# Kernel optimization log

Hardware: AMD Instinct MI355X
Metric: run time of the kernel (lower is better)

## Reference

```python
import jax
import jax.numpy as jnp
from jax import lax

D_MODEL = 1024
BATCH = 2
SEQ = 16384
DEPTH = 2

GRID_W = 64
CTX_LEN = 256
Q_BLOCK = 128
WINDOW = 128
ROPE_BASE = 10000.0
EPS = 1e-6
NEG_INF = -1e30

MLA_HEADS = 8
MLA_NOPE = 64
MLA_ROPE = 32
MLA_V = 64
MLA_Q_RANK = 256
MLA_KV_RANK = 256

GQA_HEADS = 8
GQA_KV_HEADS = 2
GQA_DIM = 64

WIN_HEADS = 8
WIN_KV_HEADS = 2
WIN_DIM = 64

CONV_CH = 512
CONV_K = 3

AB_MIX = MLA_HEADS * MLA_V + GQA_HEADS * GQA_DIM
AB_SPLIT = (MLA_Q_RANK, MLA_KV_RANK, MLA_ROPE,
            GQA_HEADS * GQA_DIM, GQA_KV_HEADS * GQA_DIM, GQA_KV_HEADS * GQA_DIM,
            AB_MIX)
AB_IN = sum(AB_SPLIT)
CD_MIX = WIN_HEADS * WIN_DIM + CONV_CH
CD_SPLIT = (WIN_HEADS * WIN_DIM, WIN_KV_HEADS * WIN_DIM, WIN_KV_HEADS * WIN_DIM,
            CONV_CH, CONV_CH, CONV_CH, CD_MIX)
CD_IN = sum(CD_SPLIT)


def rmsnorm(x, gain=None):
    xf = x.astype(jnp.float32)
    y = xf * lax.rsqrt(jnp.mean(xf * xf, axis=-1, keepdims=True) + EPS)
    if gain is not None:
        y = y * gain.astype(jnp.float32)
    return y.astype(x.dtype)


def adaln(x, mod):
    shift, scale, gate = jnp.split(mod, 3, axis=-1)
    return rmsnorm(x) * (1.0 + scale) + shift, gate


def split_cols(t, sizes):
    out, off = [], 0
    for n in sizes:
        out.append(t[..., off:off + n])
        off += n
    return out


def grid_positions(n):
    rows = n // GRID_W
    row = jnp.repeat(jnp.arange(rows, dtype=jnp.float32), GRID_W)
    col = jnp.tile(jnp.arange(GRID_W, dtype=jnp.float32), rows)
    return row, col


def rope_1d(x, pos):
    half = x.shape[-1] // 2
    inv = ROPE_BASE ** (-jnp.arange(half, dtype=jnp.float32) / half)
    ang = pos[:, None] * inv[None, :]
    cos = jnp.cos(ang)[:, None, :].astype(x.dtype)
    sin = jnp.sin(ang)[:, None, :].astype(x.dtype)
    x1, x2 = x[..., :half], x[..., half:]
    return jnp.concatenate([x1 * cos - x2 * sin, x2 * cos + x1 * sin], axis=-1)


def axial_rope(x, row, col):
    half = x.shape[-1] // 2
    return jnp.concatenate([rope_1d(x[..., :half], row), rope_1d(x[..., half:], col)], axis=-1)


def rope_tail(x, rot_dim, row, col):
    return jnp.concatenate([x[..., :-rot_dim], axial_rope(x[..., -rot_dim:], row, col)], axis=-1)


def ctx_attention(q, k, v, sink=None):
    b, l, h, d = q.shape
    hk = k.shape[2]
    g = h // hk
    qg = q.reshape(b, l, hk, g, d)
    s = jnp.einsum('bqkgd,bnkd->bkgqn', qg, k, preferred_element_type=jnp.float32) * (d ** -0.5)
    if sink is not None:
        sk = jnp.broadcast_to(sink.reshape(hk, g).astype(jnp.float32)[None, :, :, None, None], (b, hk, g, l, 1))
        p = jax.nn.softmax(jnp.concatenate([s, sk], axis=-1), axis=-1)[..., :l]
    else:
        p = jax.nn.softmax(s, axis=-1)
    o = jnp.einsum('bkgqn,bnkd->bqkgd', p.astype(v.dtype), v)
    return o.reshape(b, l, h, v.shape[-1])


def joint_dense_attention(q, k, v, kc, vc):
    b, s, h, d = q.shape
    hk = k.shape[2]
    g = h // hk
    nb = s // Q_BLOCK
    kk = jnp.concatenate([kc, k], axis=1)
    vv = jnp.concatenate([vc, v], axis=1)
    qb = jnp.moveaxis(q.reshape(b, nb, Q_BLOCK, hk, g, d), 1, 0)

    def block(qi):
        sc = jnp.einsum('bqkgd,bnkd->bkgqn', qi, kk, preferred_element_type=jnp.float32) * (d ** -0.5)
        p = jax.nn.softmax(sc, axis=-1)
        return jnp.einsum('bkgqn,bnkd->bqkgd', p.astype(vv.dtype), vv)

    o = lax.map(block, qb)
    return jnp.moveaxis(o, 0, 1).reshape(b, s, h, v.shape[-1])


def joint_window_attention(q, k, v, kc, vc, sink):
    b, s, h, d = q.shape
    hk = k.shape[2]
    g = h // hk
    nb = s // Q_BLOCK
    l = kc.shape[1]
    pad = ((0, 0), (Q_BLOCK, Q_BLOCK), (0, 0), (0, 0))
    kp, vp = jnp.pad(k, pad), jnp.pad(v, pad)

    def bands(t):
        return jnp.concatenate(
            [t[:, j * Q_BLOCK: j * Q_BLOCK + s].reshape(b, nb, Q_BLOCK, hk, t.shape[-1]) for j in range(3)], axis=2)

    kb = jnp.moveaxis(bands(kp), 1, 0)
    vb = jnp.moveaxis(bands(vp), 1, 0)
    qb = jnp.moveaxis(q.reshape(b, nb, Q_BLOCK, hk, g, d), 1, 0)
    blk = jnp.arange(nb)[:, None, None] * Q_BLOCK
    qpos = blk + jnp.arange(Q_BLOCK)[None, :, None]
    kpos = blk - Q_BLOCK + jnp.arange(3 * Q_BLOCK)[None, None, :]
    mask = (jnp.abs(qpos - kpos) <= WINDOW) & (kpos >= 0) & (kpos < s)
    sink_l = sink.reshape(hk, g).astype(jnp.float32)
    scale = d ** -0.5

    def block(args):
        qi, ki, vi, mi = args
        s_loc = jnp.einsum('bqkgd,bmkd->bkgqm', qi, ki, preferred_element_type=jnp.float32) * scale
        s_loc = jnp.where(mi[None, None, None], s_loc, NEG_INF)
        s_ctx = jnp.einsum('bqkgd,blkd->bkgql', qi, kc, preferred_element_type=jnp.float32) * scale
        s_snk = jnp.broadcast_to(sink_l[None, :, :, None, None], (b, hk, g, Q_BLOCK, 1))
        p = jax.nn.softmax(jnp.concatenate([s_ctx, s_loc, s_snk], axis=-1), axis=-1)
        return (jnp.einsum('bkgql,blkd->bqkgd', p[..., :l].astype(vc.dtype), vc)
                + jnp.einsum('bkgqm,bmkd->bqkgd', p[..., l:l + 3 * Q_BLOCK].astype(vi.dtype), vi))

    o = lax.map(block, (qb, kb, vb, mask))
    return jnp.moveaxis(o, 0, 1).reshape(b, s, h, v.shape[-1])


def short_conv(u, w):
    ch = u.shape[-1]
    return lax.conv_general_dilated(u, w[:, None, :].astype(u.dtype), window_strides=(1,),
                                    padding=((CONV_K // 2, CONV_K // 2),),
                                    dimension_numbers=('NWC', 'WIO', 'NWC'), feature_group_count=ch)


def heads_ab(pp, cq_gain, ckv_gain, w_uq, w_ukv, q_gain, k_gain, qg_gain, kg_gain):
    cq, ckv, kr, gq, gk, gv, gate = split_cols(pp, AB_SPLIT)
    lead = pp.shape[:-1]
    qa = (rmsnorm(cq, cq_gain) @ w_uq).reshape(lead + (MLA_HEADS, MLA_NOPE + MLA_ROPE))
    kv = (rmsnorm(ckv, ckv_gain) @ w_ukv).reshape(lead + (MLA_HEADS, MLA_NOPE + MLA_V))
    kr_h = jnp.broadcast_to(kr[..., None, :], lead + (MLA_HEADS, MLA_ROPE))
    ka = jnp.concatenate([kv[..., :MLA_NOPE], kr_h], axis=-1)
    va = kv[..., MLA_NOPE:]
    qb = rmsnorm(gq.reshape(lead + (GQA_HEADS, GQA_DIM)), qg_gain)
    kb = rmsnorm(gk.reshape(lead + (GQA_KV_HEADS, GQA_DIM)), kg_gain)
    vb = gv.reshape(lead + (GQA_KV_HEADS, GQA_DIM))
    return rmsnorm(qa, q_gain), rmsnorm(ka, k_gain), va, qb, kb, vb, gate


def ab_layer(x, xc, mod, mod_c, w_in, w_out, cq_gain, ckv_gain, w_uq, w_ukv, q_gain, k_gain,
             qg_gain, kg_gain, row, col, update_ctx):
    b, s, _ = x.shape
    h, gate = adaln(x, mod)
    hc, gate_c = adaln(xc, mod_c)
    wts = (cq_gain, ckv_gain, w_uq, w_ukv, q_gain, k_gain, qg_gain, kg_gain)
    qa, ka, va, qb, kb, vb, g = heads_ab(h @ w_in, *wts)
    qac, kac, vac, qbc, kbc, vbc, gc = heads_ab(hc @ w_in, *wts)
    qa, ka = rope_tail(qa, MLA_ROPE, row, col), rope_tail(ka, MLA_ROPE, row, col)
    qb, kb = axial_rope(qb, row, col), axial_rope(kb, row, col)
    oa = joint_dense_attention(qa, ka, va, kac, vac).reshape(b, s, -1)
    ob = joint_dense_attention(qb, kb, vb, kbc, vbc).reshape(b, s, -1)
    mix = jnp.concatenate([oa, ob], axis=-1) * jax.nn.silu(g)
    x = x + gate * (mix @ w_out)
    if update_ctx:
        l = xc.shape[1]
        oac = ctx_attention(qac, kac, vac).reshape(b, l, -1)
        obc = ctx_attention(qbc, kbc, vbc).reshape(b, l, -1)
        mixc = jnp.concatenate([oac, obc], axis=-1) * jax.nn.silu(gc)
        xc = xc + gate_c * (mixc @ w_out)
    return x, xc


def heads_cd(pp, q_gain, k_gain):
    pq, pk, pv, gb, gcc, gh, gate = split_cols(pp, CD_SPLIT)
    lead = pp.shape[:-1]
    q = rmsnorm(pq.reshape(lead + (WIN_HEADS, WIN_DIM)), q_gain)
    k = rmsnorm(pk.reshape(lead + (WIN_KV_HEADS, WIN_DIM)), k_gain)
    v = pv.reshape(lead + (WIN_KV_HEADS, WIN_DIM))
    return q, k, v, gb, gcc, gh, gate


def cd_layer(x, xc, mod, mod_c, w_in, w_out, q_gain, k_gain, sink, conv_w, row, col, update_ctx):
    b, s, _ = x.shape
    h, gate = adaln(x, mod)
    hc, gate_c = adaln(xc, mod_c)
    q, k, v, gb, gcv, gh, g = heads_cd(h @ w_in, q_gain, k_gain)
    qc, kc, vc, gbc, gcvc, ghc, gc = heads_cd(hc @ w_in, q_gain, k_gain)
    q, k = axial_rope(q, row, col), axial_rope(k, row, col)
    oc = joint_window_attention(q, k, v, kc, vc, sink).reshape(b, s, -1)
    od = gb * short_conv(gcv * gh, conv_w)
    mix = jnp.concatenate([oc, od], axis=-1) * jax.nn.silu(g)
    x = x + gate * (mix @ w_out)
    if update_ctx:
        l = xc.shape[1]
        occ = ctx_attention(qc, kc, vc, sink).reshape(b, l, -1)
        odc = gbc * short_conv(gcvc * ghc, conv_w)
        mixc = jnp.concatenate([occ, odc], axis=-1) * jax.nn.silu(gc)
        xc = xc + gate_c * (mixc @ w_out)
    return x, xc


def setup_inputs(seed: int = 0) -> dict:
    key = jax.random.key(seed)
    ks = iter(jax.random.split(key, 32))
    f32 = jnp.float32
    n_ab = (DEPTH + 1) // 2
    n_cd = DEPTH // 2

    def nrm(shape, scale):
        return jax.random.normal(next(ks), shape, f32) * scale

    def gain(shape):
        return 1.0 + 0.1 * jax.random.normal(next(ks), shape, f32)

    return {
        'x': nrm((BATCH, SEQ, D_MODEL), 1.0),
        'c': nrm((BATCH, D_MODEL), 1.0),
        'ctx': nrm((BATCH, CTX_LEN, D_MODEL), 1.0),
        'c_ctx': nrm((D_MODEL,), 1.0),
        'mod_w': nrm((DEPTH, D_MODEL, 3 * D_MODEL), D_MODEL ** -0.5),
        'mod_b': nrm((DEPTH, 3 * D_MODEL), 0.02),
        'ab_w_in': nrm((n_ab, D_MODEL, AB_IN), D_MODEL ** -0.5),
        'ab_w_out': nrm((n_ab, AB_MIX, D_MODEL), AB_MIX ** -0.5),
        'mla_cq_gain': gain((n_ab, MLA_Q_RANK)),
        'mla_ckv_gain': gain((n_ab, MLA_KV_RANK)),
        'mla_w_uq': nrm((n_ab, MLA_Q_RANK, MLA_HEADS * (MLA_NOPE + MLA_ROPE)), MLA_Q_RANK ** -0.5),
        'mla_w_ukv': nrm((n_ab, MLA_KV_RANK, MLA_HEADS * (MLA_NOPE + MLA_V)), MLA_KV_RANK ** -0.5),
        'mla_q_gain': gain((n_ab, MLA_NOPE + MLA_ROPE)),
        'mla_k_gain': gain((n_ab, MLA_NOPE + MLA_ROPE)),
        'gqa_q_gain': gain((n_ab, GQA_DIM)),
        'gqa_k_gain': gain((n_ab, GQA_DIM)),
        'cd_w_in': nrm((n_cd, D_MODEL, CD_IN), D_MODEL ** -0.5),
        'cd_w_out': nrm((n_cd, CD_MIX, D_MODEL), CD_MIX ** -0.5),
        'win_q_gain': gain((n_cd, WIN_DIM)),
        'win_k_gain': gain((n_cd, WIN_DIM)),
        'win_sink': nrm((n_cd, WIN_HEADS), 0.5),
        'conv_w': nrm((n_cd, CONV_K, CONV_CH), CONV_K ** -0.5),
    }


def reference(x, c, ctx, c_ctx, mod_w, mod_b, ab_w_in, ab_w_out, mla_cq_gain, mla_ckv_gain,
              mla_w_uq, mla_w_ukv, mla_q_gain, mla_k_gain, gqa_q_gain, gqa_k_gain,
              cd_w_in, cd_w_out, win_q_gain, win_k_gain, win_sink, conv_w):
    n = x.shape[1]
    row, col = grid_positions(n)
    sc = jax.nn.silu(c)
    scc = jax.nn.silu(c_ctx)
    xc = ctx
# ... rest of the reference not shown
```

## Files before the change

kernel.hip:

```cpp
#include <hip/hip_runtime.h>
#include <hip/hip_cooperative_groups.h>
#include <cstdio>
#include <cstdint>
namespace cg = cooperative_groups;

typedef unsigned short u16;
using bf16x8 = __attribute__((ext_vector_type(8))) short;
using s16x4  = __attribute__((ext_vector_type(4))) short;
using f32x16 = __attribute__((ext_vector_type(16))) float;
using u32x4  = __attribute__((ext_vector_type(4))) unsigned;
using u32x2  = __attribute__((ext_vector_type(2))) unsigned;

constexpr int NB = 2, SEQ = 16384, DM = 1024, CL = 256;
constexpr int NLAT = NB * SEQ;
constexpr int NROW = NLAT + NB * CL;
constexpr int KVLEN = CL + SEQ;
constexpr int KV2LEN = KVLEN + 128;
constexpr int LD_AB = 2432, LD_CD = 3328;
constexpr float EPS = 1e-6f;
constexpr float QS_A = 0.14724461f;
constexpr float QS_B = 0.18033688f;
constexpr float LOG2E = 1.4426950408889634f;

constexpr size_t OFF_MODV      = 0;
constexpr size_t OFF_WT_IN_AB  = 73728;
constexpr size_t OFF_WT_OUT_AB = OFF_WT_IN_AB + (size_t)LD_AB * 1024 * 2;
constexpr size_t OFF_WT_UQ     = OFF_WT_OUT_AB + (size_t)1024 * 1024 * 2;
constexpr size_t OFF_WT_UKV    = OFF_WT_UQ + (size_t)768 * 256 * 2;
constexpr size_t OFF_WT_IN_CD  = OFF_WT_UKV + (size_t)1024 * 256 * 2;
constexpr size_t OFF_WT_OUT_CD = OFF_WT_IN_CD + (size_t)3328 * 1024 * 2;
constexpr size_t OFF_XC1       = OFF_WT_OUT_CD + (size_t)1024 * 1024 * 2;
constexpr size_t OFF_H         = OFF_XC1 + (size_t)512 * 1024 * 4;
constexpr size_t OFF_PP        = OFF_H + (size_t)NROW * 1024 * 2;
constexpr size_t OFF_QA        = OFF_PP + (size_t)NROW * 3328 * 2;
constexpr size_t OFF_QCA       = OFF_QA + (size_t)NB * 8 * SEQ * 96 * 2;
constexpr size_t OFF_KA        = OFF_QCA + (size_t)NB * 8 * CL * 96 * 2;
constexpr size_t OFF_VA        = OFF_KA + (size_t)NB * 8 * KVLEN * 96 * 2;
constexpr size_t OFF_QB        = OFF_VA + (size_t)NB * 8 * KVLEN * 64 * 2;
constexpr size_t OFF_QCB       = OFF_QB + (size_t)NB * 8 * SEQ * 64 * 2;
constexpr size_t OFF_KB        = OFF_QCB + (size_t)NB * 8 * CL * 64 * 2;
constexpr size_t OFF_VB        = OFF_KB + (size_t)NB * 2 * KVLEN * 64 * 2;
constexpr size_t OFF_END       = OFF_VB + (size_t)NB * 2 * KVLEN * 64 * 2;
constexpr size_t OFF_Q2        = OFF_QA;
constexpr size_t OFF_K2        = OFF_Q2 + (size_t)NB * 8 * SEQ * 64 * 2;
constexpr size_t OFF_V2        = OFF_K2 + (size_t)NB * 2 * KV2LEN * 64 * 2;
constexpr size_t OFF_X1B       = OFF_QA + ((size_t)64 << 20);
static_assert(OFF_V2 + (size_t)NB * 2 * KV2LEN * 64 * 2 <= OFF_X1B && OFF_X1B + (size_t)NLAT * 1024 * 2 <= OFF_END, "x1 alias");
static_assert(OFF_V2 + (size_t)NB * 2 * KV2LEN * 64 * 2 <= OFF_END, "alias overflow");

constexpr int LDS_BYTES = 147456;
#ifndef MULTI_LAUNCH
#define MULTI_LAUNCH 0
#endif

struct Params {
  const float *x, *c, *ctx, *c_ctx, *mod_w, *mod_b, *ab_w_in, *ab_w_out, *cq_gain, *ckv_gain, *w_uq, *w_ukv,
      *q_gain, *k_gain, *gq_gain, *gk_gain, *cd_w_in, *cd_w_out, *win_q_gain, *win_k_gain, *win_sink, *conv_w;
  float* out;
  char* ws;
  int ph_lo, ph_hi;
};

#define SBAR() __builtin_amdgcn_sched_barrier(0)
__device__ __forceinline__ int crow(int r, int hi) { return (r & 3) + 8 * (r >> 2) + 4 * hi; }
typedef float f32x2_t __attribute__((ext_vector_type(2)));
typedef __bf16 bf16x2_t __attribute__((ext_vector_type(2)));
__device__ __forceinline__ unsigned cvtpk(float lo, float hi) { f32x2_t v = {lo, hi}; bf16x2_t b = __builtin_convertvector(v, bf16x2_t); return __builtin_bit_cast(unsigned, b); }
__device__ __forceinline__ u16 f2bf(float x) { return (u16)(cvtpk(x, 0.f) & 0xffffu); }
__device__ __forceinline__ float bf2f(u16 x) { return __uint_as_float(((unsigned)x) << 16); }
__device__ __forceinline__ float bflo(unsigned w) { return __uint_as_float(w << 16); }
__device__ __forceinline__ float bfhi(unsigned w) { return __uint_as_float(w & 0xffff0000u); }
__device__ __forceinline__ float wave_sum(float v) {
#pragma unroll
  for (int o = 32; o >= 1; o >>= 1) v += __shfl_xor(v, o);
  return v;
}
__device__ __forceinline__ int opaque_tid() { int t = threadIdx.x; asm volatile("" : "+v"(t)); return t; }
__device__ __forceinline__ float vmaxabs(const float* g, int n) { float m = 0.f; for (int i = 0; i < n; ++i) m = fmaxf(m, fabsf(g[i])); return m; }
__device__ __forceinline__ float silu_f(float g) { return g / (1.f + __expf(-g)); }


__device__ __forceinline__ void gbar(unsigned* cnt, unsigned target) {
  asm volatile("s_waitcnt vmcnt(0)" ::: "memory");
  __syncthreads();
  if (threadIdx.x == 0) {
    __builtin_amdgcn_fence(__ATOMIC_RELEASE, "agent");
    asm volatile("s_waitcnt vmcnt(0)" ::: "memory");
    __hip_atomic_fetch_add(cnt, 1u, __ATOMIC_RELAXED, __HIP_MEMORY_SCOPE_AGENT);
    unsigned sp = 0;
    while (__hip_atomic_load(cnt, __ATOMIC_RELAXED, __HIP_MEMORY_SCOPE_AGENT) < target) { __builtin_amdgcn_s_sleep(1); if (++sp > (1u << 24)) break; }
    __builtin_amdgcn_fence(__ATOMIC_ACQUIRE, "agent");
    asm volatile("s_waitcnt vmcnt(0)" ::: "memory");
  }
  __syncthreads();
}

__device__ void mod_unit(const Params& p, int u, char* lds) {
  const int tid = opaque_tid();
  const int layer = u / 96, n0 = (u % 96) * 32, col = tid & 31, ks = tid >> 5;
  const float* W = p.mod_w + (size_t)layer * 1024 * 3072 + n0 + col;
  float a0 = 0, a1 = 0, a2 = 0;
  for (int k = ks * 64; k < ks * 64 + 64; ++k) {
    float w = W[(size_t)k * 3072];
    a0 += silu_f(p.c[k]) * w; a1 += silu_f(p.c[1024 + k]) * w; a2 += silu_f(p.c_ctx[k]) * w;
  }
  float* red = (float*)lds;
  red[(0 * 16 + ks) * 32 + col] = a0; red[(1 * 16 + ks) * 32 + col] = a1; red[(2 * 16 + ks) * 32 + col] = a2;
  __syncthreads();
  if (tid < 96) {
    int w = tid >> 5, cc = tid & 31; float s = 0;
    for (int i = 0; i < 16; ++i) s += red[(w * 16 + i) * 32 + cc];
    float* modv = (float*)(p.ws + OFF_MODV);
    modv[(layer * 3 + w) * 3072 + n0 + cc] = s + p.mod_b[layer * 3072 + n0 + cc];
  }
  __syncthreads();
}

__device__ void transpose_unit(const Params& p, int u, char* lds) {
  const float* src; const float* gain = nullptr; int K, N; u16* dst; int ul;
  if (u < 608)       { ul = u;        src = p.ab_w_in;  K = 1024; N = 2336; dst = (u16*)(p.ws + OFF_WT_IN_AB); }
  else if (u < 864)  { ul = u - 608;  src = p.ab_w_out; K = 1024; N = 1024; dst = (u16*)(p.ws + OFF_WT_OUT_AB); }
  else if (u < 912)  { ul = u - 864;  src = p.w_uq;     K = 256;  N = 768;  dst = (u16*)(p.ws + OFF_WT_UQ); gain = p.cq_gain; }
  else if (u < 976)  { ul = u - 912;  src = p.w_ukv;    K = 256;  N = 1024; dst = (u16*)(p.ws + OFF_WT_UKV); gain = p.ckv_gain; }
  else if (u < 1808) { ul = u - 976;  src = p.cd_w_in;  K = 1024; N = 3328; dst = (u16*)(p.ws + OFF_WT_IN_CD); }
  else               { ul = u - 1808; src = p.cd_w_out; K = 1024; N = 1024; dst = (u16*)(p.ws + OFF_WT_OUT_CD); }
  const int nkt = K / 64, kt = ul % nkt, nt = ul / nkt, k0 = kt * 64, n0 = nt * 64, tid = opaque_tid();
  float* tile = (float*)lds;
#pragma unroll
  for (int e = 0; e < 8; ++e) {
    int i = (tid >> 6) + 8 * e, j = tid & 63, n = n0 + j;
    float v = (n < N) ? src[(size_t)(k0 + i) * N + n] : 0.f;
    if (gain) v *= gain[k0 + i];
    tile[i * 65 + j] = v;
  }
  __syncthreads();
#pragma unroll
  for (int e = 0; e < 8; ++e) {
    int i2 = (tid >> 6) + 8 * e, j2 = tid & 63;
    dst[(size_t)(n0 + i2) * K + k0 + j2] = f2bf(tile[j2 * 65 + i2]);
  }
  __syncthreads();
}

__device__ void adaln_phase(const float* xlat, const u16* xlat_bf, const float* xctx, const float* modl, u16* H) {
  const int tid = opaque_tid(), lane = tid & 63, gw = blockIdx.x * 8 + (tid >> 6), nw = gridDim.x * 8;
  for (int r = gw; r < NROW; r += nw) {
    if (xlat_bf != nullptr && r < NLAT) {
      const float* m = modl + (r >> 14) * 3072;
      u32x4 w[2]; float f[16]; float ss = 0;
#pragma unroll
      for (int i = 0; i < 2; ++i) w[i] = *(const u32x4*)(xlat_bf + (size_t)r * 1024 + 8 * (lane + 64 * i));
#pragma unroll
      for (int i = 0; i < 2; ++i)
#pragma unroll
        for (int e = 0; e < 4; ++e) { f[i * 8 + 2 * e] = bflo(w[i][e]); f[i * 8 + 2 * e + 1] = bfhi(w[i][e]); }
#pragma unroll
      for (int e = 0; e < 16; ++e) ss += f[e] * f[e];
      ss = wave_sum(ss);
      const float rstd = rsqrtf(ss * (1.f / 1024) + EPS);
#pragma unroll
      for (int i = 0; i < 2; ++i) {
        const int c = 8 * (lane + 64 * i);
        const float4 sh0 = *(const float4*)(m + c), sh1 = *(const float4*)(m + c + 4), sc0 = *(const float4*)(m + 1024 + c), sc1 = *(const float4*)(m + 1024 + c + 4);
        const float shv[8] = {sh0.x, sh0.y, sh0.z, sh0.w, sh1.x, sh1.y, sh1.z, sh1.w}, scv[8] = {sc0.x, sc0.y, sc0.z, sc0.w, sc1.x, sc1.y, sc1.z, sc1.w};
        float y[8];
#pragma unroll
        for (int e = 0; e < 8; ++e) y[e] = f[i * 8 + e] * rstd * (1.f + scv[e]) + shv[e];
        const u32x4 o = {cvtpk(y[0], y[1]), cvtpk(y[2], y[3]), cvtpk(y[4], y[5]), cvtpk(y[6], y[7])};
        *(u32x4*)(H + (size_t)r * 1024 + c) = o;
      }
      continue;
    }
    const float* src = r < NLAT ? xlat + (size_t)r * 1024 : xctx + (size_t)(r - NLAT) * 1024;
    const float* m = modl + (r < NLAT ? (r >> 14) : 2) * 3072;
    float4 v[4]; float ss = 0;
#pragma unroll
    for (int i = 0; i < 4; ++i) { v[i] = ((const float4*)src)[lane + 64 * i]; ss += v[i].x * v[i].x + v[i].y * v[i].y + v[i].z * v[i].z + v[i].w * v[i].w; }
    ss = wave_sum(ss);
    const float rstd = rsqrtf(ss * (1.f / 1024) + EPS);
#pragma unroll
    for (int i = 0; i < 4; ++i) {
      int c = 4 * (lane + 64 * i);
      float4 sh = *(const float4*)(m + c), sc = *(const float4*)(m + 1024 + c);
      float y0 = v[i].x * rstd * (1.f + sc.x) + sh.x, y1 = v[i].y * rstd * (1.f + sc.y) + sh.y;
      float y2 = v[i].z * rstd * (1.f + sc.z) + sh.z, y3 = v[i].w * rstd * (1.f + sc.w) + sh.w;
      u32x2 o = {cvtpk(y0, y1), cvtpk(y2, y3)};
      *(u32x2*)(H + (size_t)r * 1024 + c) = o;
    }
  }
}

#define GSWZ(row, colB) ((row) * 128 + ((colB) ^ ((((row) >> 1) & 7) << 4)))
struct ResPre { float4 v[16]; u32x2 w[16]; };
struct GPre { bf16x8 ra[4], rb[2]; };
__device__ __forceinline__ void gemm_preload(const u16* __restrict__ A, int lda, const u16* __restrict__ Bt, int ldb, int m0, int n0, GPre& g) {
  const int tid = opaque_tid(), srow = tid >> 3, sch = tid & 7;
  const u16* ap = A + (size_t)(m0 + srow) * lda + sch * 8;
  const u16* bp = Bt + (size_t)(n0 + srow) * ldb + sch * 8;
#pragma unroll
  for (int i = 0; i < 4; ++i) g.ra[i] = *(const bf16x8*)(ap + (size_t)(64 * i) * lda);
#pragma unroll
  for (int i = 0; i < 2; ++i) g.rb[i] = *(const bf16x8*)(bp + (size_t)(64 * i) * ldb);
}
template <int PRE>
__device__ __forceinline__ void gemm_tile(const u16* __restrict__ A, int lda, const u16* __restrict__ Bt, int ldb, int K,
                                          int m0, int n0, f32x16 (&acc)[2][2], char* lds, GPre& g, const void* resp = nullptr, ResPre* rp = nullptr) {
  const int tid = opaque_tid(), wid = tid >> 6, lane = tid & 63, r32 = lane & 31, hi = lane >> 5;
  const int wm = wid & 3, wn = wid >> 2;
  char* As = lds;
  char* Bs = lds + 98304;
  const int srow = tid >> 3, sch = tid & 7;
  const u16* ap = A + (size_t)(m0 + srow) * lda + sch * 8;
  const u16* bp = Bt + (size_t)(n0 + srow) * ldb + sch * 8;
  const int sw = GSWZ(srow, sch * 16);
  bf16x8 (&ra)[4] = g.ra; bf16x8 (&rb)[2] = g.rb;
#pragma unroll
  for (int i = 0; i < 2; ++i) for (int j = 0; j < 2; ++j) acc[i][j] = f32x16{};
  const int nk = K / 64;
  __syncthreads();
#pragma unroll
  for (int i = 0; i < 4; ++i) *(bf16x8*)(As + sw + i * 8192) = ra[i];
#pragma unroll
  for (int i = 0; i < 2; ++i) *(bf16x8*)(Bs + sw + i * 8192) = rb[i];
  if (1 < nk) {
#pragma unroll
    for (int i = 0; i < 4; ++i) ra[i] = *(const bf16x8*)(ap + (size_t)(64 * i) * lda + 64);
#pragma unroll
    for (int i = 0; i < 2; ++i) rb[i] = *(const bf16x8*)(bp + (size_t)(64 * i) * ldb + 64);
  }
  __syncthreads();
  const int arow0 = wm * 64 + r32, brow0 = wn * 64 + r32;
  int st = 0;
  for (int kt = 0; kt < nk; ++kt) {
    const int stn = (st == 2) ? 0 : st + 1;
    if (kt + 1 < nk) {
      char* An = As + stn * 32768; char* Bn = Bs + stn * 16384;
#pragma unroll
      for (int i = 0; i < 4; ++i) *(bf16x8*)(An + sw + i * 8192) = ra[i];
#pragma unroll
      for (int i = 0; i < 2; ++i) *(bf16x8*)(Bn + sw + i * 8192) = rb[i];
    }
    if (kt + 2 < nk) {
#pragma unroll
      for (int i = 0; i < 4; ++i) ra[i] = *(const bf16x8*)(ap + (size_t)(64 * i) * lda + (kt + 2) * 64);
#pragma unroll
// ... 444 lines not shown
#pragma unroll
  for (int r = 0; r < 16; ++r) { const int orow = wid * 32 + crow(r, hi);
#pragma unroll
    for (int d0 = 0; d0 < 2; ++d0) {
      const float g = bf2f(gate0[(size_t)orow * LDG + d0 * 32 + r32]);
      mix0[(size_t)orow * 1024 + d0 * 32 + r32] = f2bf(o[d0][r] * rli[r] * silu_f(g));
    } }
#undef TROW
#undef SLOAD
#undef SWRITE
#undef MASKT
}

template <int NQK, int LDG, int RING>
__device__ __forceinline__ void attn_body2(const u16* __restrict__ Qb, const u16* __restrict__ Kh, const u16* __restrict__ Vh,
                                           const int NT, const float mbound, u16* __restrict__ mix0, const u16* __restrict__ gate0, char* lds) {
  constexpr int DK = NQK * 16;
  constexpr int SHM_V = 8192, SHM_K = 17408;
  int tid_ = threadIdx.x; asm volatile("" : "+v"(tid_));
  const int tid = tid_, wid = __builtin_amdgcn_readfirstlane(tid >> 6), lane = tid & 63, r32 = lane & 31, hi = lane >> 5;
  char* V_lds = lds; char* K_lds = lds + 5 * SHM_V;
  float* wsf = (float*)(lds + 5 * SHM_V + 5 * SHM_K) + wid * 64;
  float lsA = 0, lsB = 0; f32x16 oA[2] = {}, oB[2] = {}; bf16x8 qA[NQK], qB[NQK];
  const float shift = mbound > 80.f ? mbound - 80.f : 0.f;
  const u16* Qw = Qb + (size_t)(wid * 64 + r32) * DK + hi * 8;
#pragma unroll
  for (int d0 = 0; d0 < NQK; ++d0) { qA[d0] = *(const bf16x8*)(Qw + d0 * 16); qB[d0] = *(const bf16x8*)(Qw + 32 * DK + d0 * 16); }
  const int srow = tid >> 3, sc8 = tid & 7;
  const int kst0 = KSWZ(srow, sc8 * 16), kst1 = KSWZ(srow, 128 + sc8 * 16), vst = v_st2(srow, sc8 * 8);
  const int vb0 = (int)(uintptr_t)V_lds + v_rd_base(lane);
  const bool k1on = (NQK == 6) && (sc8 < 4);
  const unsigned koff0 = srow * DK + sc8 * 8, voff0 = srow * 64 + sc8 * 8;
  struct { bf16x8 k0, k1, v0; } st[RING == 1 ? 2 : 1];
#define SLOAD(i, kr) do { const u16* kp_ = Kh + (unsigned)((kr) * DK); st[i].k0 = *(const bf16x8*)(kp_ + koff0);   \
    if (k1on) st[i].k1 = *(const bf16x8*)(kp_ + koff0 + 64);                                                           \
    const u16* vp_ = Vh + (unsigned)((kr) * 64); st[i].v0 = *(const bf16x8*)(vp_ + voff0); } while (0)
#define SWRITE(b, i) do { *(bf16x8*)(K_lds + (b) * SHM_K + kst0) = st[i].k0; if (k1on) *(bf16x8*)(K_lds + (b) * SHM_K + kst1) = st[i].k1; \
    *(bf16x8*)(V_lds + (b) * SHM_V + vst) = st[i].v0; } while (0)
#define NXS(x) ((x) + 1 == 5 ? 0 : (x) + 1)
#define UNIT(PN0, PN1, QN, KS, PO0, PO1, LSO, OO, VS) do {                                                                      \
    qkt_fin<NQK>(PN0, PN1, K_lds + (KS) * SHM_K, QN, r32, hi, shift, PO0, PO1, LSO, pa0, pa1, pa2, pa3); SBAR();               \
    pv_exp(OO, vb0 + (VS) * SHM_V, pa0, pa1, pa2, pa3, PN0, PN1); SBAR(); } while (0)
  f32x16 pA0, pA1, pB0, pB1; bf16x8 pa0, pa1, pa2, pa3;
  if constexpr (RING == 1) {
  __syncthreads();
  SLOAD(0, 0); asm volatile("s_waitcnt vmcnt(0)" ::: "memory"); SWRITE(0, 0);
  SLOAD(0, 64); SWRITE(1, 0);
  SLOAD(0, 128); SWRITE(2, 0);
  if (3 < NT) SLOAD(0, 3 * 64);
  if (4 < NT) SLOAD(1, 4 * 64);
  __syncthreads();
  qkt<NQK>(pA0, pA1, K_lds, qA, r32, hi, shift); expall(pA0, pA1);
  int c = 0;
  for (int i = 0; 2 * i + 2 < NT; ++i) {
    const int s1 = NXS(c), s2 = NXS(s1), s3 = NXS(s2), s4 = NXS(s3);
    SBAR(); if (2 * i + 3 < NT) SWRITE(s3, 0); if (2 * i + 4 < NT) SWRITE(s4, 1);
    if (2 * i + 5 < NT) SLOAD(0, (2 * i + 5) * 64); if (2 * i + 6 < NT) SLOAD(1, (2 * i + 6) * 64); SBAR();
    UNIT(pB0, pB1, qB, c, pA0, pA1, lsA, oA, c);
    UNIT(pA0, pA1, qA, s1, pB0, pB1, lsB, oB, c);
    UNIT(pB0, pB1, qB, s1, pA0, pA1, lsA, oA, s1);
    UNIT(pA0, pA1, qA, s2, pB0, pB1, lsB, oB, s1);
    __syncthreads();
    c = s2;
  }
  { const int s1 = NXS(c);
    UNIT(pB0, pB1, qB, c, pA0, pA1, lsA, oA, c);
    UNIT(pA0, pA1, qA, s1, pB0, pB1, lsB, oB, c);
    UNIT(pB0, pB1, qB, s1, pA0, pA1, lsA, oA, s1);
    finishSM(pB0, pB1, lsB, pa0, pa1, pa2, pa3); SBAR();
    pv_all(oB, vb0 + s1 * SHM_V, pa0, pa1, pa2, pa3); }
  } else if constexpr (RING == 2) {
    __syncthreads();
    SLOAD(0, 0); asm volatile("s_waitcnt vmcnt(0)" ::: "memory"); SWRITE(0, 0);
    SLOAD(0, 64); SWRITE(1, 0);
    SLOAD(0, 128); SWRITE(2, 0);
    if (3 < NT) SLOAD(0, 3 * 64);
    __syncthreads();
    qkt<NQK>(pA0, pA1, K_lds, qA, r32, hi, shift); expall(pA0, pA1);
    int c = 0;
    for (int i = 0; 2 * i + 2 < NT; ++i) {
      const int s1 = NXS(c), s2 = NXS(s1), s3 = NXS(s2), s4 = NXS(s3);
      SBAR(); if (2 * i + 3 < NT) SWRITE(s3, 0); if (2 * i + 4 < NT) SLOAD(0, (2 * i + 4) * 64); SBAR();
      UNIT(pB0, pB1, qB, c, pA0, pA1, lsA, oA, c);
      UNIT(pA0, pA1, qA, s1, pB0, pB1, lsB, oB, c);
      SBAR(); if (2 * i + 4 < NT) SWRITE(s4, 0); if (2 * i + 5 < NT) SLOAD(0, (2 * i + 5) * 64); SBAR();
      UNIT(pB0, pB1, qB, s1, pA0, pA1, lsA, oA, s1);
      UNIT(pA0, pA1, qA, s2, pB0, pB1, lsB, oB, s1);
      __syncthreads();
      c = s2;
    }
    { const int s1 = NXS(c);
      UNIT(pB0, pB1, qB, c, pA0, pA1, lsA, oA, c);
      UNIT(pA0, pA1, qA, s1, pB0, pB1, lsB, oB, c);
      UNIT(pB0, pB1, qB, s1, pA0, pA1, lsA, oA, s1);
      finishSM(pB0, pB1, lsB, pa0, pa1, pa2, pa3); SBAR();
      pv_all(oB, vb0 + s1 * SHM_V, pa0, pa1, pa2, pa3); }
  } else {
#define NX3(x) ((x) + 1 == 3 ? 0 : (x) + 1)
    __syncthreads();
    SLOAD(0, 0); asm volatile("s_waitcnt vmcnt(0)" ::: "memory"); SWRITE(0, 0);
    SLOAD(0, 64); SWRITE(1, 0);
    if (2 < NT) SLOAD(0, 128);
    __syncthreads();
    qkt<NQK>(pA0, pA1, K_lds, qA, r32, hi, shift); expall(pA0, pA1);
    int c = 0;
    for (int t = 0; t + 1 < NT; ++t) {
      const int s1 = NX3(c), s2 = NX3(s1);
      SBAR(); if (t + 2 < NT) SWRITE(s2, 0);
      if (t + 3 < NT) SLOAD(0, (t + 3) * 64); SBAR();
      UNIT(pB0, pB1, qB, c, pA0, pA1, lsA, oA, c);
      UNIT(pA0, pA1, qA, s1, pB0, pB1, lsB, oB, c);
      __syncthreads();
      c = s1;
    }
    UNIT(pB0, pB1, qB, c, pA0, pA1, lsA, oA, c);
    finishSM(pB0, pB1, lsB, pa0, pa1, pa2, pa3); SBAR();
    pv_all(oB, vb0 + c * SHM_V, pa0, pa1, pa2, pa3);
#undef NX3
  }
#undef UNIT
#undef NXS
#undef SLOAD
#undef SWRITE
  float lA, lB;
  { auto rr = __builtin_amdgcn_permlane32_swap(__float_as_uint(lsA), __float_as_uint(lsA), false, false); lA = __uint_as_float(rr[0]) + __uint_as_float(rr[1]); }
  { auto rr = __builtin_amdgcn_permlane32_swap(__float_as_uint(lsB), __float_as_uint(lsB), false, false); lB = __uint_as_float(rr[0]) + __uint_as_float(rr[1]); }
  if (hi == 0) { wsf[r32] = lA; wsf[32 + r32] = lB; }
  asm volatile("s_waitcnt lgkmcnt(0)" ::: "memory");
#pragma unroll
  for (int g = 0; g < 2; ++g) {
    float rli[16];
#pragma unroll
    for (int r = 0; r < 16; ++r) rli[r] = __builtin_amdgcn_rcpf(wsf[g * 32 + crow(r, hi)]);
#pragma unroll
    for (int r = 0; r < 16; ++r) { const int orow = wid * 64 + g * 32 + crow(r, hi);
#pragma unroll
      for (int d0 = 0; d0 < 2; ++d0) {
        const float gt = bf2f(gate0[(size_t)orow * LDG + d0 * 32 + r32]);
        const float ov = g == 0 ? oA[d0][r] : oB[d0][r];
        mix0[(size_t)orow * 1024 + d0 * 32 + r32] = f2bf(ov * rli[r] * silu_f(gt));
      } }
  }
}

__global__ void __launch_bounds__(512, 1) mega(Params p) {
  extern __shared__ __attribute__((aligned(16))) char lds[];
  cg::grid_group grid = cg::this_grid();
  const int bid = blockIdx.x, nblk = gridDim.x;
  char* ws = p.ws;
  float* modv = (float*)(ws + OFF_MODV);
  u16* H = (u16*)(ws + OFF_H);
  u16* PP = (u16*)(ws + OFF_PP);
  float* XC1 = (float*)(ws + OFF_XC1);
  unsigned* gcnt = (unsigned*)(ws + OFF_END);
  if (bid == 0 && threadIdx.x == 0) __hip_atomic_store(gcnt, 0u, __ATOMIC_RELAXED, __HIP_MEMORY_SCOPE_AGENT);

  if (p.ph_lo <= 0 && 0 < p.ph_hi) {
  for (int u = bid; u < 192; u += nblk) mod_unit(p, u, lds);
  }
  if (p.ph_lo <= 0 && 0 + 1 < p.ph_hi) grid.sync();
  if (p.ph_lo <= 1 && 1 < p.ph_hi) {
  for (int u = bid; u < 2064; u += nblk) transpose_unit(p, u, lds);
  adaln_phase(p.x, nullptr, p.ctx, modv, H);
  }
  if (p.ph_lo <= 1 && 1 + 1 < p.ph_hi) gbar(gcnt, 1u * gridDim.x);
  if (p.ph_lo <= 2 && 2 < p.ph_hi) {
  { TileIter ti(130, 19); GPre g; int nt = 0, mt = 0; const u16* Wt = (const u16*)(ws + OFF_WT_IN_AB);
    if (ti.valid()) { ti.get(mt, nt); gemm_preload(H, 1024, Wt, 1024, mt * 256, nt * 128, g); }
    while (ti.valid()) {
      f32x16 acc[2][2]; const int m0 = mt * 256, n0 = nt * 128;
      gemm_tile<0>(H, 1024, Wt, 1024, 1024, m0, n0, acc, lds, g);
      ti.next(); if (ti.valid()) { ti.get(mt, nt); gemm_preload(H, 1024, Wt, 1024, mt * 256, nt * 128, g); }
      epi_bf16(acc, PP, LD_AB, m0, n0, lds);
    } }
  }
  if (p.ph_lo <= 2 && 2 + 1 < p.ph_hi) gbar(gcnt, 2u * gridDim.x);
  if (p.ph_lo <= 3 && 3 < p.ph_hi) {
  { TileIter ti(130, 14); GPre g; int nt = 0, mt = 0;
    const u16* Wq = (const u16*)(ws + OFF_WT_UQ); const u16* Wkv = (const u16*)(ws + OFF_WT_UKV);
    if (ti.valid()) { ti.get(mt, nt); gemm_preload(nt < 6 ? PP : PP + 256, LD_AB, nt < 6 ? Wq : Wkv, 256, mt * 256, (nt < 6 ? nt : nt - 6) * 128, g); }
    while (ti.valid()) {
      f32x16 acc[2][2]; const int m0 = mt * 256, cn = nt, n0 = (nt < 6 ? nt : nt - 6) * 128;
      gemm_tile<0>(cn < 6 ? PP : PP + 256, LD_AB, cn < 6 ? Wq : Wkv, 256, 256, m0, n0, acc, lds, g);
      ti.next(); if (ti.valid()) { ti.get(mt, nt); gemm_preload(nt < 6 ? PP : PP + 256, LD_AB, nt < 6 ? Wq : Wkv, 256, mt * 256, (nt < 6 ? nt : nt - 6) * 128, g); }
      if (cn < 6) epi_bf16(acc, H, 768, m0, n0, lds); else epi_bf16(acc, (u16*)p.out, 1024, m0, n0, lds);
    } }
  }
  if (p.ph_lo <= 3 && 3 + 1 < p.ph_hi) gbar(gcnt, 3u * gridDim.x);
  if (p.ph_lo <= 4 && 4 < p.ph_hi) {
  finalize0(p);
  }
  if (p.ph_lo <= 4 && 4 + 1 < p.ph_hi) gbar(gcnt, 4u * gridDim.x);
  if (p.ph_lo <= 5 && 5 < p.ph_hi) {
  const float mbA = LOG2E * 9.7979590f * 1.02f * vmaxabs(p.q_gain, 96) * vmaxabs(p.k_gain, 96);
  const float mbB = LOG2E * 8.f * 1.02f * vmaxabs(p.gq_gain, 64) * vmaxabs(p.gk_gain, 64);
  for (int it = bid; it < 1056; it += nblk) {
    if (it < 512) {
      const int round = it >> 8, blk = it & 255, xcd = blk & 7, cl = blk >> 3;
      const int pair = xcd * 2 + round, b = pair >> 3, h = pair & 7, qoff = cl * 512;
      const size_t r0 = (size_t)b * SEQ + qoff;
      attn_body2<6, LD_AB, 2>((const u16*)(ws + OFF_QA) + ((size_t)(b * 8 + h) * SEQ + qoff) * 96,
                                  (const u16*)(ws + OFF_KA) + (size_t)(b * 8 + h) * KVLEN * 96, (const u16*)(ws + OFF_VA) + (size_t)(b * 8 + h) * KVLEN * 64,
                                  KVLEN / 64, mbA, H + r0 * 1024 + h * 64, PP + r0 * LD_AB + 1312 + h * 64, lds);
    } else if (it < 1024) {
      const int i2 = it - 512, g = i2 >> 8, blk = i2 & 255, xcd = blk & 7, cl = blk >> 3;
      const int pi = xcd >> 1, b = pi >> 1, kvh = pi & 1, idx = (xcd & 1) * 64 + g * 32 + cl;
      const int h = kvh * 4 + (idx >> 5), qoff = (idx & 31) * 512;
      const size_t r0 = (size_t)b * SEQ + qoff;
      attn_body2<4, LD_AB, 1>((const u16*)(ws + OFF_QB) + ((size_t)(b * 8 + h) * SEQ + qoff) * 64,
                           (const u16*)(ws + OFF_KB) + (size_t)(b * 2 + kvh) * KVLEN * 64, (const u16*)(ws + OFF_VB) + (size_t)(b * 2 + kvh) * KVLEN * 64,
                           KVLEN / 64, mbB, H + r0 * 1024 + 512 + h * 64, PP + r0 * LD_AB + 1312 + 512 + h * 64, lds);
    } else {
      const int ci = it - 1024, b = (ci >> 3) & 1, h = ci & 7; const bool mla = ci < 16; const int kvh = mla ? h : (h >> 2);
      const size_t r0 = (size_t)NLAT + b * CL, qrow = (size_t)(b * 8 + h) * CL;
      if (mla) attn_body<6, 0, LD_AB>((const u16*)(ws + OFF_QCA) + qrow * 96, (const u16*)(ws + OFF_KA) + (size_t)(b * 8 + kvh) * KVLEN * 96,
                                      (const u16*)(ws + OFF_VA) + (size_t)(b * 8 + kvh) * KVLEN * 64, CL / 64, 0, 0.f, mbA, H + r0 * 1024 + h * 64, PP + r0 * LD_AB + 1312 + h * 64, lds);
      else attn_body<4, 0, LD_AB>((const u16*)(ws + OFF_QCB) + qrow * 64, (const u16*)(ws + OFF_KB) + (size_t)(b * 2 + kvh) * KVLEN * 64,
                                  (const u16*)(ws + OFF_VB) + (size_t)(b * 2 + kvh) * KVLEN * 64, CL / 64, 0, 0.f, mbB, H + r0 * 1024 + 512 + h * 64, PP + r0 * LD_AB + 1312 + 512 + h * 64, lds);
    }
  }
  }
  if (p.ph_lo <= 5 && 5 + 1 < p.ph_hi) gbar(gcnt, 5u * gridDim.x);
  if (p.ph_lo <= 6 && 6 < p.ph_hi) {
  { TileIter ti(130, 8); GPre g; int nt = 0, mt = 0; const u16* Wt = (const u16*)(ws + OFF_WT_OUT_AB);
    if (ti.valid()) { ti.get(mt, nt); gemm_preload(H, 1024, Wt, 1024, mt * 256, nt * 128, g); }
    while (ti.valid()) {
      f32x16 acc[2][2]; const int m0 = mt * 256, n0 = nt * 128; const bool lat = m0 < NLAT;
      const int tid_ = opaque_tid(), wid_ = tid_ >> 6, lane_ = tid_ & 63;
      const size_t eoff = (size_t)((lat ? m0 : m0 - NLAT) + (wid_ & 3) * 64 + (lane_ >> 4)) * 1024 + n0 + (wid_ >> 2) * 64 + 4 * (lane_ & 15);
      ResPre rp;
      gemm_tile<1>(H, 1024, Wt, 1024, 1024, m0, n0, acc, lds, g, (lat ? p.x : p.ctx) + eoff, &rp);
      ti.next(); if (ti.valid()) { ti.get(mt, nt); gemm_preload(H, 1024, Wt, 1024, mt * 256, nt * 128, g); }
      if (lat) epi_res<false, true>(acc, rp, (u16*)(ws + OFF_X1B) + eoff, modv + (m0 >> 14) * 3072 + 2048, n0, lds);
      else epi_res<false, false>(acc, rp, XC1 + eoff, modv + 2 * 3072 + 2048, n0, lds);
    } }
  }
  if (p.ph_lo <= 6 && 6 + 1 < p.ph_hi) gbar(gcnt, 6u * gridDim.x);
  if (p.ph_lo <= 7 && 7 < p.ph_hi) {
  adaln_phase(nullptr, (const u16*)(ws + OFF_X1B), XC1, modv + 3 * 3072, H);
  }
  if (p.ph_lo <= 7 && 7 + 1 < p.ph_hi) gbar(gcnt, 7u * gridDim.x);
  if (p.ph_lo <= 8 && 8 < p.ph_hi) {
  { TileIter ti(130, 26); GPre g; int nt = 0, mt = 0; const u16* Wt = (const u16*)(ws + OFF_WT_IN_CD);
    if (ti.valid()) { ti.get(mt, nt); gemm_preload(H, 1024, Wt, 1024, mt * 256, nt * 128, g); }
    while (ti.valid()) {
      f32x16 acc[2][2]; const int m0 = mt * 256, n0 = nt * 128;
      gemm_tile<0>(H, 1024, Wt, 1024, 1024, m0, n0, acc, lds, g);
      ti.next(); if (ti.valid()) { ti.get(mt, nt); gemm_preload(H, 1024, Wt, 1024, mt * 256, nt * 128, g); }
      epi_bf16(acc, PP, LD_CD, m0, n0, lds);
    } }
  }
  if (p.ph_lo <= 8 && 8 + 1 < p.ph_hi) gbar(gcnt, 8u * gridDim.x);
  if (p.ph_lo <= 9 && 9 < p.ph_hi) {
  finalize1(p);
  }
  if (p.ph_lo <= 9 && 9 + 1 < p.ph_hi) gbar(gcnt, 9u * gridDim.x);
  if (p.ph_lo <= 10 && 10 < p.ph_hi) {
  const float mbW = LOG2E * 8.f * 1.02f * vmaxabs(p.win_q_gain, 64) * vmaxabs(p.win_k_gain, 64);
  for (int it = bid; it < 1024; it += nblk) {
    const int g = it >> 8, blk = it & 255, xcd = blk & 7, cl = blk >> 3;
    const int pi = xcd >> 1, b = pi >> 1, kvh = pi & 1, idx = (xcd & 1) * 128 + g * 32 + cl;
    const int h = kvh * 4 + (idx >> 6), qblk = idx & 63;
    const size_t r0 = (size_t)b * SEQ + qblk * 256;
    attn_body<4, 1, LD_CD>((const u16*)(ws + OFF_Q2) + ((size_t)(b * 8 + h) * SEQ + qblk * 256) * 64,
                    (const u16*)(ws + OFF_K2) + (size_t)(b * 2 + kvh) * KV2LEN * 64, (const u16*)(ws + OFF_V2) + (size_t)(b * 2 + kvh) * KV2LEN * 64,
                    12, qblk * 256, p.win_sink[h] * LOG2E, mbW, H + r0 * 1024 + h * 64, PP + r0 * LD_CD + 2304 + h * 64, lds);
  }
  }
  if (p.ph_lo <= 10 && 10 + 1 < p.ph_hi) gbar(gcnt, 10u * gridDim.x);
  if (p.ph_lo <= 11 && 11 < p.ph_hi) {
  { TileIter ti(128, 8); GPre g; int nt = 0, mt = 0; const u16* Wt = (const u16*)(ws + OFF_WT_OUT_CD);
    if (ti.valid()) { ti.get(mt, nt); gemm_preload(H, 1024, Wt, 1024, mt * 256, nt * 128, g); }
    while (ti.valid()) {
      f32x16 acc[2][2]; const int m0 = mt * 256, n0 = nt * 128;
      const int tid_ = opaque_tid(), wid_ = tid_ >> 6, lane_ = tid_ & 63;
      const size_t eoff = (size_t)(m0 + (wid_ & 3) * 64 + (lane_ >> 4)) * 1024 + n0 + (wid_ >> 2) * 64 + 4 * (lane_ & 15);
      ResPre rp;
      gemm_tile<2>(H, 1024, Wt, 1024, 1024, m0, n0, acc, lds, g, (const u16*)(ws + OFF_X1B) + eoff, &rp);
      ti.next(); if (ti.valid()) { ti.get(mt, nt); gemm_preload(H, 1024, Wt, 1024, mt * 256, nt * 128, g); }
      epi_res<true, false>(acc, rp, p.out + eoff, modv + 3 * 3072 + (m0 >> 14) * 3072 + 2048, n0, lds);
    } }
  }
}

extern "C" void kernel_launch(void* const* d_in, const int* in_sizes, int n_in, void* d_out, int out_size, void* d_ws, size_t ws_size, hipStream_t stream) {
  static int grid_blocks = 0;
  if (!grid_blocks) {
    if (n_in != 22 || out_size != NLAT * DM || ws_size < OFF_END + 4096) {
      fprintf(stderr, "kernel_launch: shape/ws mismatch n_in %d out %d ws %zu need %zu\n", n_in, out_size, ws_size, (size_t)OFF_END);
      return;
    }
    if (hipFuncSetAttribute((const void*)mega, hipFuncAttributeMaxDynamicSharedMemorySize, LDS_BYTES) != hipSuccess) {
      fprintf(stderr, "kernel_launch: hipFuncSetAttribute failed\n"); return;
    }
    int dev = 0, cus = 0, per_cu = 0;
    (void)hipGetDevice(&dev);
    (void)hipDeviceGetAttribute(&cus, hipDeviceAttributeMultiprocessorCount, dev);
    (void)hipOccupancyMaxActiveBlocksPerMultiprocessor(&per_cu, mega, 512, LDS_BYTES);
    if (per_cu < 1) { fprintf(stderr, "kernel_launch: occupancy 0\n"); return; }
    grid_blocks = cus;
  }
  Params p{};
  p.x = (const float*)d_in[0]; p.c = (const float*)d_in[1]; p.ctx = (const float*)d_in[2]; p.c_ctx = (const float*)d_in[3];
  p.mod_w = (const float*)d_in[4]; p.mod_b = (const float*)d_in[5]; p.ab_w_in = (const float*)d_in[6]; p.ab_w_out = (const float*)d_in[7];
  p.cq_gain = (const float*)d_in[8]; p.ckv_gain = (const float*)d_in[9]; p.w_uq = (const float*)d_in[10]; p.w_ukv = (const float*)d_in[11];
  p.q_gain = (const float*)d_in[12]; p.k_gain = (const float*)d_in[13]; p.gq_gain = (const float*)d_in[14]; p.gk_gain = (const float*)d_in[15];
  p.cd_w_in = (const float*)d_in[16]; p.cd_w_out = (const float*)d_in[17]; p.win_q_gain = (const float*)d_in[18]; p.win_k_gain = (const float*)d_in[19];
  p.win_sink = (const float*)d_in[20]; p.conv_w = (const float*)d_in[21];
  p.out = (float*)d_out; p.ws = (char*)d_ws;
#if MULTI_LAUNCH
  for (int ph = 0; ph < 12; ++ph) {
    p.ph_lo = ph; p.ph_hi = ph + 1;
    hipLaunchKernelGGL(mega, dim3(grid_blocks), dim3(512), LDS_BYTES, stream, p);
  }
#else
  p.ph_lo = 0; p.ph_hi = 12;
  void* args[] = {&p};
  hipError_t e = hipLaunchCooperativeKernel((void*)mega, dim3(grid_blocks), dim3(512), args, LDS_BYTES, stream);
  if (e != hipSuccess) fprintf(stderr, "cooperative launch failed: %s (grid %d)\n", hipGetErrorString(e), grid_blocks);
#endif
}
```

Measured before the change: 4.006 ms.

## Replace flat atomic grid barrier with hierarchical per-XCD barrier

Swaps the single global atomic-counter barrier between phases for a two-level barrier: blocks first arrive on a per-XCD counter, and only the last block per XCD touches a top-level counter and generation word. Per-XCD block counts are discovered once after the initial grid.sync and cached in a small LDS slot. The aim is to cut cross-die atomic contention and barrier latency across the eleven phase boundaries. It adds complexity, spin timeouts, and reliance on the XCC_ID hardware register and consistent XCD assignment.

```diff
diff --git a/kernel.hip b/kernel.hip
--- a/kernel.hip
+++ b/kernel.hip
@@ -48,7 +48,7 @@
 static_assert(OFF_V2 + (size_t)NB * 2 * KV2LEN * 64 * 2 <= OFF_X1B && OFF_X1B + (size_t)NLAT * 1024 * 2 <= OFF_END, "x1 alias");
 static_assert(OFF_V2 + (size_t)NB * 2 * KV2LEN * 64 * 2 <= OFF_END, "alias overflow");
 
-constexpr int LDS_BYTES = 147456;
+constexpr int LDS_BYTES = 147456 + 256;
 #ifndef MULTI_LAUNCH
 #define MULTI_LAUNCH 0
 #endif
@@ -91,6 +91,69 @@
     while (__hip_atomic_load(cnt, __ATOMIC_RELAXED, __HIP_MEMORY_SCOPE_AGENT) < target) { __builtin_amdgcn_s_sleep(1); if (++sp > (1u << 24)) break; }
     __builtin_amdgcn_fence(__ATOMIC_ACQUIRE, "agent");
     asm volatile("s_waitcnt vmcnt(0)" ::: "memory");
+  }
+  __syncthreads();
+}
+
+
+#define XB_TMO      128
+#define XB_XCNT(j)  (256  + 64 * (j))
+#define XB_XSUB(j)  (1280 + 64 * (j))
+#define XB_XGEN(j)  (2304 + 64 * (j))
+#define XB_TOP      3328
+#define XB_TOPGEN   3392
+#define XCD_BAR_WORDS 3456
+#define XB_SPIN_CAP (1u << 20)
+#define LAS __attribute__((address_space(3)))
+__device__ __forceinline__ unsigned xb_ld(unsigned* p)              { return __hip_atomic_load(p, __ATOMIC_RELAXED, __HIP_MEMORY_SCOPE_AGENT); }
+__device__ __forceinline__ unsigned xb_add(unsigned* p, unsigned v) { return __hip_atomic_fetch_add(p, v, __ATOMIC_RELAXED, __HIP_MEMORY_SCOPE_AGENT); }
+__device__ __forceinline__ unsigned xb_xcc_id() { return (unsigned)__builtin_amdgcn_s_getreg((3 << 11) | 20) & 0xFu; }
+#define XB_SPIN(cond, bar) do { unsigned _sp = 0; while (cond) { __builtin_amdgcn_s_sleep(1); \
+    if ((++_sp & 255u) == 0u) { if (xb_ld(&(bar)[XB_TMO])) break; if (_sp > XB_SPIN_CAP) { atomicAdd(&(bar)[XB_TMO], 1u); break; } } } } while (0)
+struct XcdBarrier { unsigned* bar; unsigned x; volatile LAS unsigned* st; };
+__device__ __forceinline__ XcdBarrier xcd_barrier_post(unsigned* bar, volatile LAS unsigned* st) {
+  XcdBarrier b; b.bar = bar; b.x = xb_xcc_id(); b.st = st;
+  if (threadIdx.x == 0) (void)xb_add(&bar[XB_XCNT(b.x)], 1u);
+  return b;
+}
+__device__ __forceinline__ void xcd_barrier_complete(unsigned* bar, unsigned x, unsigned& nloc, unsigned& nx) {
+  const unsigned G = gridDim.x * gridDim.y * gridDim.z;
+  unsigned sum, cnt, mine, sp = 0u;
+  for (;;) {
+    sum = 0u; cnt = 0u; mine = 0u;
+#pragma unroll
+    for (unsigned j = 0; j < 16; ++j) { const unsigned c = xb_ld(&bar[XB_XCNT(j)]); sum += c; cnt += (c > 0u) ? 1u : 0u; mine = (j == x) ? c : mine; }
+    if (sum == G) break;
+    __builtin_amdgcn_s_sleep(1);
+    if ((++sp & 255u) == 0u) { if (xb_ld(&bar[XB_TMO])) break; if (sp > XB_SPIN_CAP) { atomicAdd(&bar[XB_TMO], 1u); break; } }
+  }
+  nloc = mine > 0u ? mine : 1u; nx = cnt > 0u ? cnt : 1u;
+}
+__device__ __forceinline__ void xcd_barrier(const XcdBarrier& b) {
+  asm volatile("s_waitcnt vmcnt(0)" ::: "memory");
+  __syncthreads();
+  if (threadIdx.x == 0) {
+    unsigned* bar = b.bar;
+    __builtin_amdgcn_s_waitcnt(0);
+    unsigned nloc = b.st[0], nx = b.st[1];
+    if (nloc == 0u) { xcd_barrier_complete(bar, b.x, nloc, nx); b.st[0] = nloc; b.st[1] = nx; }
+    const unsigned old = xb_add(&bar[XB_XSUB(b.x)], 1u);
+    const unsigned gen = old / nloc;
+    if (old + 1u == (gen + 1u) * nloc) {
+      __builtin_amdgcn_fence(__ATOMIC_RELEASE, "agent");
+      asm volatile("s_waitcnt vmcnt(0)" ::: "memory");
+      const unsigned og = xb_add(&bar[XB_TOP], 1u);
+      const unsigned tg = og / nx;
+      if (og + 1u == (tg + 1u) * nx) xb_add(&bar[XB_TOPGEN], 1u);
+      else XB_SPIN(xb_ld(&bar[XB_TOPGEN]) == tg, bar);
+      __builtin_amdgcn_fence(__ATOMIC_ACQUIRE, "agent");
+      xb_add(&bar[XB_XGEN(b.x)], 1u);
+      asm volatile("s_waitcnt vmcnt(0)" ::: "memory");
+    } else {
+      XB_SPIN(xb_ld(&bar[XB_XGEN(b.x)]) == gen, bar);
+      __builtin_amdgcn_fence(__ATOMIC_ACQUIRE, "agent");
+      asm volatile("s_waitcnt vmcnt(0)" ::: "memory");
+    }
   }
   __syncthreads();
 }
@@ -841,18 +904,21 @@
   u16* H = (u16*)(ws + OFF_H);
   u16* PP = (u16*)(ws + OFF_PP);
   float* XC1 = (float*)(ws + OFF_XC1);
-  unsigned* gcnt = (unsigned*)(ws + OFF_END);
-  if (bid == 0 && threadIdx.x == 0) __hip_atomic_store(gcnt, 0u, __ATOMIC_RELAXED, __HIP_MEMORY_SCOPE_AGENT);
+  unsigned* xbar = (unsigned*)(ws + OFF_END);
+  if (bid == 0) for (int i = threadIdx.x; i < XCD_BAR_WORDS; i += 512) __hip_atomic_store(xbar + i, 0u, __ATOMIC_RELAXED, __HIP_MEMORY_SCOPE_AGENT);
+  volatile LAS unsigned* xst = (volatile LAS unsigned*)(lds + LDS_BYTES - 256);
+  if (threadIdx.x == 0) { xst[0] = 0u; xst[1] = 0u; }
+  XcdBarrier xb; xb.bar = xbar; xb.x = 0u; xb.st = xst;
 
   if (p.ph_lo <= 0 && 0 < p.ph_hi) {
   for (int u = bid; u < 192; u += nblk) mod_unit(p, u, lds);
   }
-  if (p.ph_lo <= 0 && 0 + 1 < p.ph_hi) grid.sync();
+  if (p.ph_lo <= 0 && 0 + 1 < p.ph_hi) { grid.sync(); xb = xcd_barrier_post(xbar, xst); }
   if (p.ph_lo <= 1 && 1 < p.ph_hi) {
   for (int u = bid; u < 2064; u += nblk) transpose_unit(p, u, lds);
   adaln_phase(p.x, nullptr, p.ctx, modv, H);
   }
-  if (p.ph_lo <= 1 && 1 + 1 < p.ph_hi) gbar(gcnt, 1u * gridDim.x);
+  if (p.ph_lo <= 1 && 1 + 1 < p.ph_hi) xcd_barrier(xb);
   if (p.ph_lo <= 2 && 2 < p.ph_hi) {
   { TileIter ti(130, 19); GPre g; int nt = 0, mt = 0; const u16* Wt = (const u16*)(ws + OFF_WT_IN_AB);
     if (ti.valid()) { ti.get(mt, nt); gemm_preload(H, 1024, Wt, 1024, mt * 256, nt * 128, g); }
@@ -863,7 +929,7 @@
       epi_bf16(acc, PP, LD_AB, m0, n0, lds);
     } }
   }
-  if (p.ph_lo <= 2 && 2 + 1 < p.ph_hi) gbar(gcnt, 2u * gridDim.x);
+  if (p.ph_lo <= 2 && 2 + 1 < p.ph_hi) xcd_barrier(xb);
   if (p.ph_lo <= 3 && 3 < p.ph_hi) {
   { TileIter ti(130, 14); GPre g; int nt = 0, mt = 0;
     const u16* Wq = (const u16*)(ws + OFF_WT_UQ); const u16* Wkv = (const u16*)(ws + OFF_WT_UKV);
@@ -875,11 +941,11 @@
       if (cn < 6) epi_bf16(acc, H, 768, m0, n0, lds); else epi_bf16(acc, (u16*)p.out, 1024, m0, n0, lds);
     } }
   }
-  if (p.ph_lo <= 3 && 3 + 1 < p.ph_hi) gbar(gcnt, 3u * gridDim.x);
+  if (p.ph_lo <= 3 && 3 + 1 < p.ph_hi) xcd_barrier(xb);
   if (p.ph_lo <= 4 && 4 < p.ph_hi) {
   finalize0(p);
   }
-  if (p.ph_lo <= 4 && 4 + 1 < p.ph_hi) gbar(gcnt, 4u * gridDim.x);
+  if (p.ph_lo <= 4 && 4 + 1 < p.ph_hi) xcd_barrier(xb);
   if (p.ph_lo <= 5 && 5 < p.ph_hi) {
   const float mbA = LOG2E * 9.7979590f * 1.02f * vmaxabs(p.q_gain, 96) * vmaxabs(p.k_gain, 96);
   const float mbB = LOG2E * 8.f * 1.02f * vmaxabs(p.gq_gain, 64) * vmaxabs(p.gk_gain, 64);
@@ -909,7 +975,7 @@
     }
   }
   }
-  if (p.ph_lo <= 5 && 5 + 1 < p.ph_hi) gbar(gcnt, 5u * gridDim.x);
+  if (p.ph_lo <= 5 && 5 + 1 < p.ph_hi) xcd_barrier(xb);
   if (p.ph_lo <= 6 && 6 < p.ph_hi) {
   { TileIter ti(130, 8); GPre g; int nt = 0, mt = 0; const u16* Wt = (const u16*)(ws + OFF_WT_OUT_AB);
     if (ti.valid()) { ti.get(mt, nt); gemm_preload(H, 1024, Wt, 1024, mt * 256, nt * 128, g); }
@@ -924,11 +990,11 @@
       else epi_res<false, false>(acc, rp, XC1 + eoff, modv + 2 * 3072 + 2048, n0, lds);
     } }
   }
-  if (p.ph_lo <= 6 && 6 + 1 < p.ph_hi) gbar(gcnt, 6u * gridDim.x);
+  if (p.ph_lo <= 6 && 6 + 1 < p.ph_hi) xcd_barrier(xb);
   if (p.ph_lo <= 7 && 7 < p.ph_hi) {
   adaln_phase(nullptr, (const u16*)(ws + OFF_X1B), XC1, modv + 3 * 3072, H);
   }
-  if (p.ph_lo <= 7 && 7 + 1 < p.ph_hi) gbar(gcnt, 7u * gridDim.x);
+  if (p.ph_lo <= 7 && 7 + 1 < p.ph_hi) xcd_barrier(xb);
   if (p.ph_lo <= 8 && 8 < p.ph_hi) {
   { TileIter ti(130, 26); GPre g; int nt = 0, mt = 0; const u16* Wt = (const u16*)(ws + OFF_WT_IN_CD);
     if (ti.valid()) { ti.get(mt, nt); gemm_preload(H, 1024, Wt, 1024, mt * 256, nt * 128, g); }
@@ -939,11 +1005,11 @@
       epi_bf16(acc, PP, LD_CD, m0, n0, lds);
     } }
   }
-  if (p.ph_lo <= 8 && 8 + 1 < p.ph_hi) gbar(gcnt, 8u * gridDim.x);
+  if (p.ph_lo <= 8 && 8 + 1 < p.ph_hi) xcd_barrier(xb);
   if (p.ph_lo <= 9 && 9 < p.ph_hi) {
   finalize1(p);
   }
-  if (p.ph_lo <= 9 && 9 + 1 < p.ph_hi) gbar(gcnt, 9u * gridDim.x);
+  if (p.ph_lo <= 9 && 9 + 1 < p.ph_hi) xcd_barrier(xb);
   if (p.ph_lo <= 10 && 10 < p.ph_hi) {
   const float mbW = LOG2E * 8.f * 1.02f * vmaxabs(p.win_q_gain, 64) * vmaxabs(p.win_k_gain, 64);
   for (int it = bid; it < 1024; it += nblk) {
@@ -956,7 +1022,7 @@
                     12, qblk * 256, p.win_sink[h] * LOG2E, mbW, H + r0 * 1024 + h * 64, PP + r0 * LD_CD + 2304 + h * 64, lds);
   }
   }
-  if (p.ph_lo <= 10 && 10 + 1 < p.ph_hi) gbar(gcnt, 10u * gridDim.x);
+  if (p.ph_lo <= 10 && 10 + 1 < p.ph_hi) xcd_barrier(xb);
   if (p.ph_lo <= 11 && 11 < p.ph_hi) {
   { TileIter ti(128, 8); GPre g; int nt = 0, mt = 0; const u16* Wt = (const u16*)(ws + OFF_WT_OUT_CD);
     if (ti.valid()) { ti.get(mt, nt); gemm_preload(H, 1024, Wt, 1024, mt * 256, nt * 128, g); }
@@ -975,7 +1041,7 @@
 extern "C" void kernel_launch(void* const* d_in, const int* in_sizes, int n_in, void* d_out, int out_size, void* d_ws, size_t ws_size, hipStream_t stream) {
   static int grid_blocks = 0;
   if (!grid_blocks) {
-    if (n_in != 22 || out_size != NLAT * DM || ws_size < OFF_END + 4096) {
+    if (n_in != 22 || out_size != NLAT * DM || ws_size < OFF_END + 16384) {
       fprintf(stderr, "kernel_launch: shape/ws mismatch n_in %d out %d ws %zu need %zu\n", n_in, out_size, ws_size, (size_t)OFF_END);
       return;
     }
```

After: 3.892 ms. 1.03x faster.
